# Optimization experiments

Hardware: AMD Instinct MI355X
Metric: run time of the kernel (lower is better)

## Reference

```python
import math
import jax, jax.numpy as jnp
from jax import lax
import numpy as np

D_MODEL = 1024
BATCH = 16
SEQ = 2048
DEPTH = 2
DEC_BATCH = 32
DEC_SEQ = 8
PAST_LEN = 16384

GLA_HEADS = 4
GLA_DK = D_MODEL // 2
GLA_DV = D_MODEL
GLA_DK_HEAD = GLA_DK // GLA_HEADS
GLA_DV_HEAD = GLA_DV // GLA_HEADS
GATE_RANK = 16
GATE_TAU = 16.0
GLA_CHUNK = 64
WINDOWS = (128, 512, 2048)
DILATIONS = (1, 4, 16)
N_GROUPS = 3
HEAD_DIM = 64
HEADS_PER_GROUP = D_MODEL // HEAD_DIM
KV_HEADS = 4
Q_PER_KV = HEADS_PER_GROUP // KV_HEADS
Q_BLOCK = 128
N_BUCKETS = 32
MAX_EXACT = 16
MAX_DISTANCE = 2048
D_FF = -(-8 * D_MODEL // (3 * 256)) * 256
EPS = 1e-6


def rmsnorm(x, g):
    x32 = x.astype(jnp.float32)
    y = x32 * lax.rsqrt(jnp.mean(x32 * x32, axis=-1, keepdims=True) + EPS)
    return (y * g.astype(jnp.float32)).astype(x.dtype)


def swiglu(u, w_gate_up, w_down):
    gate, up = jnp.split(u @ w_gate_up, 2, axis=-1)
    return (jax.nn.silu(gate) * up) @ w_down


def t5_buckets(dist):
    d = np.asarray(dist)
    large = MAX_EXACT + (np.log(np.maximum(d, 1) / MAX_EXACT) / np.log(MAX_DISTANCE / MAX_EXACT)
                         * (N_BUCKETS - MAX_EXACT)).astype(np.int64)
    large = np.minimum(large, N_BUCKETS - 1)
    return np.where(d < MAX_EXACT, d, large).astype(np.int32)


def gla_recurrence(q, k, v, g, s0):
    B, T, H, DK = q.shape
    DV = v.shape[-1]
    c = math.gcd(T, GLA_CHUNK)
    n = T // c

    def blocks(a):
        return a.astype(jnp.float32).reshape(B, n, c, H, a.shape[-1]).transpose(1, 0, 3, 2, 4)

    causal = jnp.tril(jnp.ones((c, c), dtype=bool))

    def step(s, inp):
        qc, kc, vc, gc = inp
        b = jnp.cumsum(gc, axis=2)
        o_inter = jnp.einsum('bhid,bhde->bhie', qc * jnp.exp(b), s)
        diff = b[:, :, :, None, :] - b[:, :, None, :, :]
        decay = jnp.exp(jnp.where(causal[:, :, None], diff, -jnp.inf))
        attn = jnp.sum(qc[:, :, :, None, :] * kc[:, :, None, :, :] * decay, axis=-1)
        o_intra = jnp.einsum('bhij,bhje->bhie', attn, vc)
        b_last = b[:, :, -1, :]
        s_new = jnp.exp(b_last)[..., None] * s + jnp.einsum(
            'bhjd,bhje->bhde', kc * jnp.exp(b_last[:, :, None, :] - b), vc)
        return s_new, o_inter + o_intra

    s, o = lax.scan(step, s0.astype(jnp.float32), (blocks(q), blocks(k), blocks(v), blocks(g)))
    o = o.transpose(1, 0, 3, 2, 4).reshape(B, T, H, DV)
    return o, s


def gla_mixer(u, s0, w_in, w_a2, b_a, g_onorm, w_o):
    B, T, _ = u.shape
    p = u @ w_in
    q, k, v, r, a = jnp.split(p, [GLA_DK, 2 * GLA_DK, 2 * GLA_DK + GLA_DV, 2 * GLA_DK + 2 * GLA_DV], axis=-1)
    q = q.reshape(B, T, GLA_HEADS, GLA_DK_HEAD) * GLA_DK_HEAD ** -0.5
    k = k.reshape(B, T, GLA_HEADS, GLA_DK_HEAD)
    v = v.reshape(B, T, GLA_HEADS, GLA_DV_HEAD)
    g = jax.nn.log_sigmoid((a @ w_a2 + b_a).astype(jnp.float32)) / GATE_TAU
    g = g.reshape(B, T, GLA_HEADS, GLA_DK_HEAD)
    o, s = gla_recurrence(q, k, v, g, s0)
    o = rmsnorm(o, g_onorm).astype(u.dtype).reshape(B, T, GLA_DV)
    o = o * jax.nn.silu(r)
    return o @ w_o, s.astype(u.dtype)


def dilated_group(q, kv, start, dil, n_keys, bias):
    Tq = q.shape[1]
    q_pos = start + jnp.arange(Tq)
    idx = q_pos[:, None] - dil * jnp.arange(n_keys)[None, :]
    valid = idx >= 0
    kvg = kv[:, jnp.maximum(idx, 0)]
    s = jnp.einsum('bqhgd,bqkhd->bqhgk', q, kvg[:, :, :, 0]).astype(jnp.float32) * HEAD_DIM ** -0.5
    s = jnp.where(valid[None, :, None, None, :], s + bias, -jnp.inf)
    m = jnp.max(s, axis=-1, keepdims=True)
    p = jnp.exp(s - m)
    l = jnp.sum(p, axis=-1, keepdims=True)
    o = jnp.einsum('bqhgk,bqkhd->bqhgd', (p / l).astype(kv.dtype), kvg[:, :, :, 1])
    lse = (m + jnp.log(l))[..., 0]
    return o, lse


def mix_groups(q, starts, kvs, biases):
    outs, lses = [], []
    for gi in range(N_GROUPS):
        o, lse = dilated_group(q[:, :, gi], kvs[gi], starts[gi], DILATIONS[gi],
                               WINDOWS[gi] // DILATIONS[gi] + 1, biases[gi])
        outs.append(o.astype(jnp.float32))
        lses.append(lse)
    w = jax.nn.softmax(jnp.stack(lses, axis=0), axis=0)
    o = jnp.sum(w[..., None] * jnp.stack(outs, axis=0), axis=0)
    return o.astype(q.dtype)


def dilated_mixer(u, kvs, starts, w_q, w_o, biases):
    B, T, _ = u.shape
    q = (u @ w_q).reshape(B, T, N_GROUPS, KV_HEADS, Q_PER_KV, HEAD_DIM)
    if starts is None:
        nblk = T // Q_BLOCK
        qb = q.reshape(B, nblk, Q_BLOCK, N_GROUPS, KV_HEADS, Q_PER_KV, HEAD_DIM).swapaxes(0, 1)

        def blk(args):
            qi, i = args
            start = i * Q_BLOCK
            return mix_groups(qi, (start,) * N_GROUPS, kvs, biases)

        o = lax.map(blk, (qb, jnp.arange(nblk)))
        o = o.swapaxes(0, 1).reshape(B, T, HEADS_PER_GROUP * HEAD_DIM)
    else:
        o = mix_groups(q, starts, kvs, biases).reshape(B, T, HEADS_PER_GROUP * HEAD_DIM)
    return o @ w_o


def trunk(x, gla_s0, win_past, norm_g, w_in_a, w_a2, b_a, g_onorm, w_o_a, g_kv, w_kv,
          w_q_b, w_o_b, rel_bias, w_gate_up, w_down):
    n_a = DEPTH // 2
    B, T, _ = x.shape
    biases = []
    for gi in range(N_GROUPS):
        nk = WINDOWS[gi] // DILATIONS[gi] + 1
        bk = jnp.asarray(t5_buckets(DILATIONS[gi] * np.arange(nk)))
        tab = rel_bias[bk][:, gi * HEADS_PER_GROUP:(gi + 1) * HEADS_PER_GROUP]
        biases.append(tab.T.reshape(KV_HEADS, Q_PER_KV, nk).astype(jnp.float32))
    h = x
    gla_states = []
    kvs, starts, win_new = None, None, None
    for l in range(DEPTH):
        if l < n_a:
            y, s = gla_mixer(rmsnorm(h, norm_g[l, 0]), gla_s0[l], w_in_a[l], w_a2[l], b_a[l],
                             g_onorm[l], w_o_a[l])
            gla_states.append(s)
        else:
            if l == n_a:
                kv = (rmsnorm(h, g_kv) @ w_kv).reshape(B, T, N_GROUPS, 2, KV_HEADS, HEAD_DIM)
                kvs, starts, win_new = [], [], []
                for gi in range(N_GROUPS):
                    new = kv[:, :, gi]
                    if win_past is None:
                        full, start = new, 0
                    else:
                        full = jnp.concatenate([win_past[gi].astype(new.dtype), new], axis=1)
                        start = win_past[gi].shape[1]
                    kvs.append(full)
                    starts.append(start)
                    win_new.append(full[:, full.shape[1] - min(WINDOWS[gi], full.shape[1]):])
            y = dilated_mixer(rmsnorm(h, norm_g[l, 0]), kvs, None if win_past is None else tuple(starts),
                              w_q_b[l - n_a], w_o_b[l - n_a], biases)
        h = h + rmsnorm(y, norm_g[l, 1])
        h = h + rmsnorm(swiglu(rmsnorm(h, norm_g[l, 2]), w_gate_up[l], w_down[l]), norm_g[l, 3])
    return h, jnp.stack(gla_states, axis=0), win_new


def setup_inputs(seed: int = 0) -> dict:
    key = jax.random.key(seed)
    ks = jax.random.split(key, 20)
    n_a = DEPTH // 2
    n_b = DEPTH - n_a
    f32 = jnp.float32
    nrm = lambda k, shp, sc: jax.random.normal(k, shp, f32) * sc
    x_prompt = nrm(ks[0], (BATCH, SEQ, D_MODEL), 1.0)
    x_sample = nrm(ks[1], (DEC_BATCH, DEC_SEQ, D_MODEL), 1.0)
    state_gla = nrm(ks[2], (n_a, DEC_BATCH, GLA_HEADS, GLA_DK_HEAD, GLA_DV_HEAD), 0.5)
    cache_win1 = nrm(ks[3], (DEC_BATCH, min(WINDOWS[0], PAST_LEN), 2, KV_HEADS, HEAD_DIM), 1.0)
    cache_win2 = nrm(ks[4], (DEC_BATCH, min(WINDOWS[1], PAST_LEN), 2, KV_HEADS, HEAD_DIM), 1.0)
    cache_win3 = nrm(ks[5], (DEC_BATCH, min(WINDOWS[2], PAST_LEN), 2, KV_HEADS, HEAD_DIM), 1.0)
    norm_g = 1.0 + nrm(ks[6], (DEPTH, 4, D_MODEL), 0.02)
    w_in_a = nrm(ks[7], (n_a, D_MODEL, 2 * GLA_DK + 2 * GLA_DV + GATE_RANK), D_MODEL ** -0.5)
    w_a2 = nrm(ks[8], (n_a, GATE_RANK, GLA_DK), GATE_RANK ** -0.5)
    b_a = nrm(ks[9], (n_a, GLA_DK), 0.1)
    g_onorm = 1.0 + nrm(ks[10], (n_a, GLA_DV_HEAD), 0.02)
    w_o_a = nrm(ks[11], (n_a, GLA_DV, D_MODEL), GLA_DV ** -0.5)
    g_kv = 1.0 + nrm(ks[12], (D_MODEL,), 0.02)
    w_kv = nrm(ks[13], (D_MODEL, N_GROUPS * 2 * KV_HEADS * HEAD_DIM), D_MODEL ** -0.5)
    w_q_b = nrm(ks[14], (n_b, D_MODEL, N_GROUPS * HEADS_PER_GROUP * HEAD_DIM), D_MODEL ** -0.5)
    w_o_b = nrm(ks[15], (n_b, HEADS_PER_GROUP * HEAD_DIM, D_MODEL), (HEADS_PER_GROUP * HEAD_DIM) ** -0.5)
    rel_bias = nrm(ks[16], (N_BUCKETS, N_GROUPS * HEADS_PER_GROUP), 0.1)
    w_gate_up = nrm(ks[17], (DEPTH, D_MODEL, 2 * D_FF), D_MODEL ** -0.5)
    w_down = nrm(ks[18], (DEPTH, D_FF, D_MODEL), D_FF ** -0.5)
    return {'x_prompt': x_prompt, 'x_sample': x_sample, 'state_gla': state_gla,
            'cache_win1': cache_win1, 'cache_win2': cache_win2, 'cache_win3': cache_win3,
            'norm_g': norm_g, 'w_in_a': w_in_a, 'w_a2': w_a2, 'b_a': b_a, 'g_onorm': g_onorm,
            'w_o_a': w_o_a, 'g_kv': g_kv, 'w_kv': w_kv, 'w_q_b': w_q_b, 'w_o_b': w_o_b,
            'rel_bias': rel_bias, 'w_gate_up': w_gate_up, 'w_down': w_down}


def reference(x_prompt, x_sample, state_gla, cache_win1, cache_win2, cache_win3, norm_g, w_in_a,
              w_a2, b_a, g_onorm, w_o_a, g_kv, w_kv, w_q_b, w_o_b, rel_bias, w_gate_up, w_down):
    n_a = DEPTH // 2
    s0_prompt = jnp.zeros((n_a, x_prompt.shape[0], GLA_HEADS, GLA_DK_HEAD, GLA_DV_HEAD), x_prompt.dtype)
    y_prompt, gla_prompt, win_prompt = trunk(
        x_prompt, s0_prompt, None, norm_g, w_in_a, w_a2, b_a, g_onorm, w_o_a, g_kv, w_kv,
        w_q_b, w_o_b, rel_bias, w_gate_up, w_down)
    y_sample, gla_sample, win_sample = trunk(
        x_sample, state_gla, (cache_win1, cache_win2, cache_win3), norm_g, w_in_a, w_a2, b_a,
        g_onorm, w_o_a, g_kv, w_kv, w_q_b, w_o_b, rel_bias, w_gate_up, w_down)
    return (y_prompt, y_sample, gla_prompt, win_prompt[0], win_prompt[1], win_prompt[2],
            gla_sample, win_sample[0], win_sample[1], win_sample[2])
```

## Files before the change

kernel.hip:

```cpp
#include <hip/hip_runtime.h>
#include <hip/hip_cooperative_groups.h>
#include <cstdio>
#include <cstdint>
namespace cg = cooperative_groups;
#ifndef GEMM_REP
#define GEMM_REP 1
#endif

constexpr int D = 1024, PB = 16, PT = 2048, SB = 32, ST = 8, PAST = 16384;
constexpr int NP = PB * PT;
constexpr int NS = SB * ST;
constexpr int MT = NP + NS;
constexpr int GH = 4, GDK = 128, GDV = 256, RANK = 16;
constexpr int NIN = 3088;
constexpr int NWIN = 3072;
constexpr int FF = 2816, NGU = 2 * FF;
constexpr int NKV = 1536, NQ = 3072, NKVQ = NKV + NQ;
constexpr int NKEYS = 129;
constexpr float EPS = 1e-6f;
constexpr size_t OFF_YP = 0, OFF_YS = 33554432, OFF_GLAP = 33816576, OFF_W1P = 35913728, OFF_W2P = 36962304, OFF_W3P = 41156608,
                 OFF_GLAS = 57933824, OFF_W1S = 62128128, OFF_W2S = 64225280, OFF_W3S = 72613888, OUT_TOTAL = 106168320;
constexpr size_t MiB = 1u << 20;
constexpr size_t WS_CTL = 0;
constexpr size_t WS_WIN = 1 * MiB;
// ... 243 lines not shown
        if constexpr (ALIGN_EPI) { if (wr == 0) PG8_BAR; }
        if constexpr (!Epi::AFTER_DRAIN) { E(acc, cur, wr, wc, fr, fq); S.done(cur); }
        if (!has_next) break;
#pragma unroll
        for (int a = 0; a < 2; ++a)
#pragma unroll
            for (int b = 0; b < 2; ++b)
#pragma unroll
                for (int m = 0; m < 4; ++m)
#pragma unroll
                    for (int n = 0; n < 2; ++n) acc[a][b][m][n] = (f32x4){0.f, 0.f, 0.f, 0.f};
        cur = nxt; cA = nA; cB = nB; ++ui;
        if constexpr (ALIGN_EPI) { if (wr == 1) PG8_BAR; }
    }
    PG8_WAIT_V(0);
    if constexpr (!ALIGN_EPI) { if (wr == 0) PG8_BAR; }
    PG8_BAR;
    if constexpr (Epi::AFTER_DRAIN) { E.fused(acc, cur, wr, wc, fr, fq, lds, wid, lane); S.done(cur); }
#undef PG8_SA
#undef PG8_SB
#undef PG8_STAGE
#undef PG8_LDA
#undef PG8_LDB
#undef PG8_MMA
#undef PG8_WAIT_V
#undef PG8_WAIT_L
#undef PG8_BAR
#undef PG8_SCHED
}
}
#ifndef GEMM_REP
#define GEMM_REP 1
#endif
#ifndef GLA_REP
#define GLA_REP 1
#endif
#ifndef ATT_REP
#define ATT_REP 1
#endif

__device__ __forceinline__ void transpose_item(const float* Wsrc, int ldsrc, const float* gain, float scale, bf16* dst, int lddst, LAS float* scr, int lane) {
#pragma unroll 8
    for (int i = 0; i < 32; ++i) { const int kk = 2 * i + (lane >> 5); const float gsc = gain ? gain[kk] * scale : scale; scr[kk * 33 + (lane & 31)] = Wsrc[(size_t)kk * ldsrc + (lane & 31)] * gsc; }
    asm volatile("s_waitcnt lgkmcnt(0)" ::: "memory");
    const int c = lane & 7;
#pragma unroll
    for (int j = 0; j < 4; ++j) { const int n = (lane >> 3) + 8 * j; const LAS float* s = scr + (8 * c) * 33 + n;
        u32x4 o; o.x = pk2(s[0 * 33], s[1 * 33]); o.y = pk2(s[2 * 33], s[3 * 33]); o.z = pk2(s[4 * 33], s[5 * 33]); o.w = pk2(s[6 * 33], s[7 * 33]);
        *(u32x4*)(dst + (size_t)n * lddst + 8 * c) = o; }
    asm volatile("s_waitcnt lgkmcnt(0)" ::: "memory");
}
__device__ __forceinline__ int t5_bucket(int d) {
    if (d < 16) return d;
    int v = 16 + (int)(log((double)d / 16.0) / log(128.0) * 16.0);
    return v < 31 ? v : 31;
}
struct In {
    const float *xp, *xs, *state, *c1, *c2, *c3, *norm_g, *w_in, *w_a2, *b_a, *gon, *w_o_a, *g_kv, *w_kv, *w_q, *w_o_b, *rel_bias, *w_gu, *w_down;
};
__device__ __forceinline__ void p0_prologue(LAS unsigned char* lds, const In& I, unsigned char* ws, float* out, int vcu, int G, int tid) {
    const int lane = tid & 63, wave = tid >> 6;
    LAS float* wa = (LAS float*)lds;
    LAS float* scr = (LAS float*)(lds + 65536 + wave * 8448);
    for (int i = tid; i < 1024 * 16; i += 512) { const int k = i >> 4, r = i & 15; wa[i] = I.w_in[(size_t)k * NIN + NWIN + r] * I.norm_g[k]; }
    __syncthreads();
    const int gw = vcu * NWAVES + wave, NGW = G * NWAVES;
// ... 118 lines not shown
            __syncthreads();
            for (int tt = 0; tt < nb; ++tt) {
                const float ve = sv[tt * 256 + e]; float acc = 0.f;
                const LAS f32x4* g4 = (const LAS f32x4*)(sg + tt * 128 + 64 * dh); const LAS f32x4* k4 = (const LAS f32x4*)(sk + tt * 128 + 64 * dh); const LAS f32x4* q4 = (const LAS f32x4*)(sq + tt * 128 + 64 * dh);
#pragma unroll
                for (int i4 = 0; i4 < 16; ++i4) { const f32x4 gg = g4[i4], kk = k4[i4], qq = q4[i4];
#pragma unroll
                    for (int c = 0; c < 4; ++c) { S[4 * i4 + c] = S[4 * i4 + c] * gg[c] + kk[c] * ve; acc += qq[c] * S[4 * i4 + c]; } }
                so[(tt * 2 + dh) * 256 + e] = acc;
            }
            __syncthreads();
            for (int tt = wave; tt < nb; tt += 8) {
                const int e0 = lane * 4; const f32x4 o0 = *(const LAS f32x4*)(so + (tt * 2 + 0) * 256 + e0), o1 = *(const LAS f32x4*)(so + (tt * 2 + 1) * 256 + e0);
                const f32x4 o = o0 + o1; const float ss = wave_sum((o[0] * o[0] + o[1] * o[1]) + (o[2] * o[2] + o[3] * o[3])); const float rstd = rsqrtf(ss * (1.f / 256.f) + EPS);
                const size_t row = (size_t)(row0 + t0 + tt); const u32x2 rr = *(const u32x2*)(P + row * NWIN + 2048 + h * 256 + e0); const f32x4 gn = *(const f32x4*)(I.gon + e0);
                const float r0 = bflo(rr.x), r1 = bfhi(rr.x), r2 = bflo(rr.y), r3 = bfhi(rr.y);
                u32x2 w; w.x = pk2(o[0] * rstd * gn[0] * silu_f(r0), o[1] * rstd * gn[1] * silu_f(r1)); w.y = pk2(o[2] * rstd * gn[2] * silu_f(r2), o[3] * rstd * gn[3] * silu_f(r3));
                *(u32x2*)(XB + row * D + h * 256 + e0) = w;
            }
        }
#pragma unroll
        for (int i = 0; i < 64; ++i) Sout[(size_t)(64 * dh + i) * 256 + e] = S[i];
    }
}

typedef short bf16x8 __attribute__((ext_vector_type(8)));
typedef short s16x4 __attribute__((ext_vector_type(4)));
typedef float f32x16 __attribute__((ext_vector_type(16)));
__device__ __forceinline__ s16x4 vtr(const LAS unsigned char* p) { return __builtin_bit_cast(s16x4, __builtin_amdgcn_ds_read_tr16_b64_v4i16((LAS s16x4*)p)); }

typedef float f32x4v __attribute__((ext_vector_type(4)));
__device__ __forceinline__ int qk_off(int t, int d) { return t * 272 + d * 2; }
__device__ __forceinline__ int r128_off(int r, int c) { return r * 144 + c * 2; }
__device__ __forceinline__ void gla_mfma_phase(LAS unsigned char* lds, const bf16* P, const float* Abuf, const In& I, float* out, bf16* XB, int vcu, int G, int tid) {
    const int lane = tid & 63, w = tid >> 6, r32 = lane & 31, h2 = lane >> 5, d = tid & 127, tq = tid >> 7;
    LAS unsigned char* QT = lds; LAS unsigned char* KT = lds + 17408; LAS unsigned char* KDT = lds + 34816; LAS unsigned char* AT = lds + 53248;
    LAS float* OST = (LAS float*)lds;
    LAS unsigned char* Vt = lds + 65536;
    LAS float* SA = (LAS float*)(lds + 98304);
    LAS float* TOT = (LAS float*)(lds + 102400);
    LAS float* DL = (LAS float*)(lds + 104448);
    LAS float* GL = (LAS float*)(lds + 104960);
    LAS float* SW2 = (LAS float*)(lds + 137728);
    const int vlane = ((lane >> 4) & 1) * 32 + (lane & 3) * 8 + ((lane & 15) >> 2) * 64;
    for (int u = vcu; u < 192; u += G) {
        int b, hh, T, row0; const float* S0; float* Sout;
        if (u < 64) { b = u >> 2; hh = u & 3; T = PT; row0 = b * PT; S0 = nullptr; Sout = out + OFF_GLAP + (size_t)(b * 4 + hh) * 32768; }
        else { const int su = u - 64; b = su >> 2; hh = su & 3; T = ST; row0 = NP + b * ST; S0 = I.state + (size_t)(b * 4 + hh) * 32768; Sout = out + OFF_GLAS + (size_t)(b * 4 + hh) * 32768; }
        __syncthreads();
        for (int i = tid; i < 2048; i += 512) SW2[i] = I.w_a2[(i >> 7) * 512 + hh * 128 + (i & 127)];
        if (tid < 128) SW2[2048 + tid] = I.b_a[hh * 128 + tid];
        f32x16 S[4];
#pragma unroll
        for (int db = 0; db < 4; ++db)
#pragma unroll
            for (int rg = 0; rg < 16; ++rg) S[db][rg] = S0 ? S0[(size_t)(32 * db + (rg & 3) + 8 * (rg >> 2) + 4 * h2) * 256 + 32 * w + r32] : 0.f;
#pragma unroll 1
        for (int t0 = 0; t0 < T; t0 += 64) {
            const int nv = (T - t0) < 64 ? (T - t0) : 64; const size_t rbase = (size_t)(row0 + t0);
            __syncthreads();
            for (int i = tid; i < 1024; i += 512) SA[i] = (i >> 4) < nv ? Abuf[(rbase + (i >> 4)) * 16 + (i & 15)] : 0.f;
            for (int q = tid; q < 2048; q += 512) { const int n = q >> 5, ch = q & 31; u32x4 v = {0u, 0u, 0u, 0u};
                if (n < nv) v = *(const u32x4*)(P + (rbase + n) * NWIN + 1024 + hh * 256 + ch * 8);
                *(LAS u32x4*)(Vt + ((n >> 3) * 8 + (ch >> 2)) * 512 + (n & 7) * 64 + (ch & 3) * 16) = v; }
            __syncthreads();
            float run = 0.f;
#pragma unroll 2
            for (int i = 0; i < 16; ++i) { const int tt = 16 * tq + i; float x = SW2[2048 + d];
                const LAS f32x4v* a4 = (const LAS f32x4v*)(SA + tt * 16);
#pragma unroll
                for (int q = 0; q < 4; ++q) { const f32x4v av = a4[q]; x += av[0] * SW2[(4 * q) * 128 + d] + av[1] * SW2[(4 * q + 1) * 128 + d] + av[2] * SW2[(4 * q + 2) * 128 + d] + av[3] * SW2[(4 * q + 3) * 128 + d]; }
                const float ls = fminf(x, 0.f) - __logf(1.f + __expf(-fabsf(x)));
                run += (tt < nv) ? ls * (1.f / 16.f) : 0.f; GL[tt * 128 + d] = run; }
            TOT[tq * 128 + d] = run;
            __syncthreads();
            float pre = 0.f, blast = 0.f;
#pragma unroll
            for (int q = 0; q < 4; ++q) { const float tv = TOT[q * 128 + d]; blast += tv; if (q < tq) pre += tv; }
            const float dl = __expf(blast);
            if (tq == 0) DL[d] = dl;
            unsigned kdp[8];
#pragma unroll
            for (int i = 0; i < 16; i += 2) {
                const int tt = 16 * tq + i; const bool ok0 = tt < nv, ok1 = tt + 1 < nv;
                const bf16* pr0 = P + (rbase + (ok0 ? tt : 0)) * NWIN + hh * 128 + d; const bf16* pr1 = P + (rbase + (ok1 ? tt + 1 : 0)) * NWIN + hh * 128 + d;
                const float q0 = ok0 ? bf2f(pr0[0]) : 0.f, k0 = ok0 ? bf2f(pr0[512]) : 0.f, q1 = ok1 ? bf2f(pr1[0]) : 0.f, k1 = ok1 ? bf2f(pr1[512]) : 0.f;
                const float b0 = pre + GL[tt * 128 + d], b1 = pre + GL[(tt + 1) * 128 + d];
                const float qt0 = q0 * __expf(b0), qt1 = q1 * __expf(b1), kt0 = k0 * __expf(-b0), kt1 = k1 * __expf(-b1);
                *(LAS unsigned short*)(QT + qk_off(tt, d)) = (unsigned short)(pk2(qt0, 0.f) & 0xffffu); *(LAS unsigned short*)(QT + qk_off(tt + 1, d)) = (unsigned short)(pk2(qt1, 0.f) & 0xffffu);
                *(LAS unsigned short*)(KT + qk_off(tt, d)) = (unsigned short)(pk2(kt0, 0.f) & 0xffffu); *(LAS unsigned short*)(KT + qk_off(tt + 1, d)) = (unsigned short)(pk2(kt1, 0.f) & 0xffffu);
                kdp[i >> 1] = pk2(kt0 * dl, kt1 * dl); }
            { u32x4 k0 = {kdp[0], kdp[1], kdp[2], kdp[3]}, k1 = {kdp[4], kdp[5], kdp[6], kdp[7]};
              *(LAS u32x4*)(KDT + r128_off(d, 16 * tq)) = k0; *(LAS u32x4*)(KDT + r128_off(d, 16 * tq + 8)) = k1; }
            __syncthreads();
#pragma unroll
            for (int tt2 = 0; tt2 < 2; ++tt2) { const int Tl = 2 * w + tt2, ti = Tl >> 2, tj = Tl & 3; const int lr = lane & 15, kq = lane >> 4;
                f32x4v acc = {0.f, 0.f, 0.f, 0.f};
                if (ti >= tj) {
#pragma unroll
                    for (int ks = 0; ks < 4; ++ks) { const bf16x8 a = *(const LAS bf16x8*)(QT + qk_off(16 * ti + lr, 32 * ks + 8 * kq)); const bf16x8 bb = *(const LAS bf16x8*)(KT + qk_off(16 * tj + lr, 32 * ks + 8 * kq));
                        acc = __builtin_amdgcn_mfma_f32_16x16x32_bf16(a, bb, acc, 0, 0, 0); } }
#pragma unroll
                for (int rg = 0; rg < 4; ++rg) { const int i = 16 * ti + 4 * kq + rg, j = 16 * tj + lr; const float v = (j <= i) ? acc[rg] : 0.f;
                    *(LAS unsigned short*)(AT + r128_off(i, j)) = (unsigned short)(pk2(v, 0.f) & 0xffffu); } }
            __syncthreads();
            f32x16 o0 = {0.f, 0.f, 0.f, 0.f, 0.f, 0.f, 0.f, 0.f, 0.f, 0.f, 0.f, 0.f, 0.f, 0.f, 0.f, 0.f}, o1 = o0;
#pragma unroll
            for (int db = 0; db < 4; ++db)
#pragma unroll
                for (int s = 0; s < 2; ++s) {
                    u32x4 sw; sw.x = pk2(S[db][8 * s + 0], S[db][8 * s + 1]); sw.y = pk2(S[db][8 * s + 2], S[db][8 * s + 3]); sw.z = pk2(S[db][8 * s + 4], S[db][8 * s + 5]); sw.w = pk2(S[db][8 * s + 6], S[db][8 * s + 7]);
                    const bf16x8 sb = __builtin_bit_cast(bf16x8, sw);
                    const int dd = 32 * db + 16 * s + 4 * h2;
                    const u32x2 a00 = *(const LAS u32x2*)(QT + qk_off(r32, dd)), a01 = *(const LAS u32x2*)(QT + qk_off(r32, dd + 8));
                    const u32x2 a10 = *(const LAS u32x2*)(QT + qk_off(32 + r32, dd)), a11 = *(const LAS u32x2*)(QT + qk_off(32 + r32, dd + 8));
                    const u32x4 A0 = {a00.x, a00.y, a01.x, a01.y}, A1 = {a10.x, a10.y, a11.x, a11.y};
                    o0 = __builtin_amdgcn_mfma_f32_32x32x16_bf16(__builtin_bit_cast(bf16x8, A0), sb, o0, 0, 0, 0);
                    o1 = __builtin_amdgcn_mfma_f32_32x32x16_bf16(__builtin_bit_cast(bf16x8, A1), sb, o1, 0, 0, 0);
                    __builtin_amdgcn_sched_barrier(0);
                }
            bf16x8 vf[4];
#pragma unroll
            for (int ks = 0; ks < 4; ++ks) { const LAS unsigned char* vb = Vt + ((2 * ks + h2) * 8 + w) * 512 + vlane; const s16x4 x0 = vtr(vb), x1 = vtr(vb + 256);
                vf[ks] = (bf16x8){x0[0], x0[1], x0[2], x0[3], x1[0], x1[1], x1[2], x1[3]}; }
#pragma unroll
            for (int ks = 0; ks < 4; ++ks) {
                if (ks < 2) { const bf16x8 a = *(const LAS bf16x8*)(AT + r128_off(r32, 16 * ks + 8 * h2)); o0 = __builtin_amdgcn_mfma_f32_32x32x16_bf16(a, vf[ks], o0, 0, 0, 0); }
                { const bf16x8 a = *(const LAS bf16x8*)(AT + r128_off(32 + r32, 16 * ks + 8 * h2)); o1 = __builtin_amdgcn_mfma_f32_32x32x16_bf16(a, vf[ks], o1, 0, 0, 0); } }
            __builtin_amdgcn_sched_barrier(0);
#pragma unroll
            for (int db = 0; db < 4; ++db) {
                __builtin_amdgcn_sched_barrier(0);
#pragma unroll
                for (int rq = 0; rq < 4; ++rq) { const f32x4v dv = *(const LAS f32x4v*)(DL + 32 * db + 8 * rq + 4 * h2);
                    S[db][4 * rq + 0] *= dv[0]; S[db][4 * rq + 1] *= dv[1]; S[db][4 * rq + 2] *= dv[2]; S[db][4 * rq + 3] *= dv[3]; }
#pragma unroll
                for (int ks = 0; ks < 4; ++ks) { const bf16x8 a = *(const LAS bf16x8*)(KDT + r128_off(32 * db + r32, 16 * ks + 8 * h2)); S[db] = __builtin_amdgcn_mfma_f32_32x32x16_bf16(a, vf[ks], S[db], 0, 0, 0); } }
            __syncthreads();
#pragma unroll
            for (int rg = 0; rg < 16; ++rg) { const int i = (rg & 3) + 8 * (rg >> 2) + 4 * h2; OST[i * 256 + 32 * w + r32] = o0[rg]; OST[(32 + i) * 256 + 32 * w + r32] = o1[rg]; }
            __syncthreads();
#pragma unroll 1
            for (int ii = 0; ii < 8; ++ii) { const int i = 8 * w + ii; if (i >= nv) break;
                const f32x4v o = *(const LAS f32x4v*)(OST + i * 256 + 4 * lane); const float ss = wave_sum((o[0] * o[0] + o[1] * o[1]) + (o[2] * o[2] + o[3] * o[3])); const float rstd = rsqrtf(ss * (1.f / 256.f) + EPS);
                const size_t row = rbase + i; const u32x2 rr = *(const u32x2*)(P + row * NWIN + 2048 + hh * 256 + 4 * lane); const f32x4v gn = *(const f32x4v*)(I.gon + 4 * lane);
                u32x2 ww; ww.x = pk2(o[0] * rstd * gn[0] * silu_f(bflo(rr.x)), o[1] * rstd * gn[1] * silu_f(bfhi(rr.x))); ww.y = pk2(o[2] * rstd * gn[2] * silu_f(bflo(rr.y)), o[3] * rstd * gn[3] * silu_f(bfhi(rr.y)));
                *(u32x2*)(XB + row * D + hh * 256 + 4 * lane) = ww; }
        }
#pragma unroll
        for (int db = 0; db < 4; ++db)
#pragma unroll
            for (int rg = 0; rg < 16; ++rg) Sout[(size_t)(32 * db + (rg & 3) + 8 * (rg >> 2) + 4 * h2) * 256 + 32 * w + r32] = S[db][rg];
    }
    __syncthreads();
}

__device__ __forceinline__ void attn_simple_phase(LAS unsigned char* lds, const bf16* Qb, const bf16* KV, const In& I, const float* biasT, bf16* XB, int vcu, int G, int tid, int row_lo, int row_hi) {
    const int lane = tid & 63, wave = tid >> 6; const int gw = vcu * NWAVES + wave, NGW = G * NWAVES;
    LAS float* sqw = (LAS float*)(lds + wave * 10240);
    LAS float* sp = sqw + 256;
    for (int task = gw + row_lo * 4; task < row_hi * 4; task += NGW) {
        const int row = task >> 2, kvh = task & 3; const bool prompt = row < NP;
        const int b = prompt ? (row >> 11) : ((row - NP) >> 3), t = prompt ? (row & 2047) : ((row - NP) & 7);
#pragma unroll
        for (int g = 0; g < 3; ++g) {
            const int dil = g == 0 ? 1 : (g == 1 ? 4 : 16), Wg = g == 0 ? 128 : (g == 1 ? 512 : 2048); const float* cache = g == 0 ? I.c1 : (g == 1 ? I.c2 : I.c3);
            asm volatile("s_waitcnt lgkmcnt(0)" ::: "memory");
#pragma unroll
            for (int i = 0; i < 4; ++i) sqw[lane + 64 * i] = bf2f(Qb[(size_t)row * NQ + g * 1024 + kvh * 256 + lane + 64 * i]);
            asm volatile("s_waitcnt lgkmcnt(0)" ::: "memory");
#pragma unroll 1
            for (int rd = 0; rd < 3; ++rd) {
                const int j = rd * 64 + lane; bool valid = j < NKEYS; const bf16* kb = nullptr; const float* kf = nullptr;
                if (prompt) { const int idx = t - dil * j; valid = valid && idx >= 0; kb = KV + (size_t)(b * PT + (idx < 0 ? 0 : idx)) * NKV + g * 512 + kvh * 64; }
                else { const int idf = Wg + t - dil * j; if (idf >= Wg) kb = KV + (size_t)(NP + b * ST + (idf - Wg)) * NKV + g * 512 + kvh * 64; else kf = cache + ((size_t)(b * Wg + (idf < 0 ? 0 : idf)) * 2) * 256 + kvh * 64; }
                float d0 = 0.f, d1 = 0.f, d2 = 0.f, d3 = 0.f;
                if (valid) {
#pragma unroll 1
                    for (int c = 0; c < 8; ++c) { float kv[8];
                        if (kb) { const u32x4 w = *(const u32x4*)(kb + c * 8); kv[0] = bflo(w.x); kv[1] = bfhi(w.x); kv[2] = bflo(w.y); kv[3] = bfhi(w.y); kv[4] = bflo(w.z); kv[5] = bfhi(w.z); kv[6] = bflo(w.w); kv[7] = bfhi(w.w); }
                        else { const f32x4 w0 = *(const f32x4*)(kf + c * 8), w1 = *(const f32x4*)(kf + c * 8 + 4); kv[0] = w0[0]; kv[1] = w0[1]; kv[2] = w0[2]; kv[3] = w0[3]; kv[4] = w1[0]; kv[5] = w1[1]; kv[6] = w1[2]; kv[7] = w1[3]; }
// ... 98 lines not shown
                            const s16x4 a0 = vtr(vb), a1 = vtr(vb + 1024), c0 = vtr(vb + 512), c1 = vtr(vb + 1536);
                            const bf16x8 va = {a0[0], a0[1], a0[2], a0[3], a1[0], a1[1], a1[2], a1[3]}, vc = {c0[0], c0[1], c0[2], c0[3], c1[0], c1[1], c1[2], c1[3]};
                            O0 = __builtin_amdgcn_mfma_f32_32x32x16_bf16(va, pb, O0, 0, 0, 0);
                            O1 = __builtin_amdgcn_mfma_f32_32x32x16_bf16(vc, pb, O1, 0, 0, 0);
                        }
                    }
                }
                bf16* srow = SCR + qrow * D + hd * 64 + 4 * h; float* lrow = LST + (qrow * 16 + hd) * 2;
                if (gi > 0) {
                    const float mp = lrow[0], lp = lrow[1]; const float mn = fmaxf(m, mp), fa = exp2f(mp - mn), fb = exp2f(m - mn);
                    l = l * fb + lp * fa; m = mn;
#pragma unroll
                    for (int rq = 0; rq < 4; ++rq) { const u32x2 w0 = *(const u32x2*)(srow + 8 * rq), w1 = *(const u32x2*)(srow + 32 + 8 * rq);
                        O0[4 * rq + 0] = O0[4 * rq + 0] * fb + bflo(w0.x) * fa; O0[4 * rq + 1] = O0[4 * rq + 1] * fb + bfhi(w0.x) * fa; O0[4 * rq + 2] = O0[4 * rq + 2] * fb + bflo(w0.y) * fa; O0[4 * rq + 3] = O0[4 * rq + 3] * fb + bfhi(w0.y) * fa;
                        O1[4 * rq + 0] = O1[4 * rq + 0] * fb + bflo(w1.x) * fa; O1[4 * rq + 1] = O1[4 * rq + 1] * fb + bfhi(w1.x) * fa; O1[4 * rq + 2] = O1[4 * rq + 2] * fb + bflo(w1.y) * fa; O1[4 * rq + 3] = O1[4 * rq + 3] * fb + bfhi(w1.y) * fa; }
                }
                if (gi < 2) {
                    if (h == 0) { lrow[0] = m; lrow[1] = l; }
#pragma unroll
                    for (int rq = 0; rq < 4; ++rq) { u32x2 w0, w1; w0.x = pk2(O0[4 * rq], O0[4 * rq + 1]); w0.y = pk2(O0[4 * rq + 2], O0[4 * rq + 3]); w1.x = pk2(O1[4 * rq], O1[4 * rq + 1]); w1.y = pk2(O1[4 * rq + 2], O1[4 * rq + 3]);
                        *(u32x2*)(srow + 8 * rq) = w0; *(u32x2*)(srow + 32 + 8 * rq) = w1; }
                } else {
                    const float li = 1.f / l; bf16* orow = XB + qrow * D + hd * 64 + 4 * h;
#pragma unroll
                    for (int rq = 0; rq < 4; ++rq) { u32x2 w0, w1; w0.x = pk2(O0[4 * rq] * li, O0[4 * rq + 1] * li); w0.y = pk2(O0[4 * rq + 2] * li, O0[4 * rq + 3] * li); w1.x = pk2(O1[4 * rq] * li, O1[4 * rq + 1] * li); w1.y = pk2(O1[4 * rq + 2] * li, O1[4 * rq + 3] * li);
                        *(u32x2*)(orow + 8 * rq) = w0; *(u32x2*)(orow + 32 + 8 * rq) = w1; }
                }
            }
        }
    }
    __syncthreads();
}

struct Args { const float* in[19]; float* out; unsigned char* ws; int ph_lo, ph_hi; };
__global__ void __launch_bounds__(NWAVES * 64, 2) fwd(Args a) {
    extern __shared__ __attribute__((aligned(16))) unsigned char lds_raw[];
    LAS unsigned char* lds = (LAS unsigned char*)lds_raw;
    cg::grid_group grid = cg::this_grid();
    const int tid = threadIdx.x, G = gridDim.x; const int bx = blockIdx.x; const int vcu = (G % 8 == 0) ? (bx % 8) * (G / 8) + bx / 8 : bx;
    In I; I.xp = a.in[0]; I.xs = a.in[1]; I.state = a.in[2]; I.c1 = a.in[3]; I.c2 = a.in[4]; I.c3 = a.in[5]; I.norm_g = a.in[6]; I.w_in = a.in[7]; I.w_a2 = a.in[8]; I.b_a = a.in[9]; I.gon = a.in[10];
    I.w_o_a = a.in[11]; I.g_kv = a.in[12]; I.w_kv = a.in[13]; I.w_q = a.in[14]; I.w_o_b = a.in[15]; I.rel_bias = a.in[16]; I.w_gu = a.in[17]; I.w_down = a.in[18];
    unsigned char* ws = a.ws; float* out = a.out;
    bf16* XB0 = (bf16*)(ws + WS_XB0); bf16* XB1 = (bf16*)(ws + WS_XB1); bf16* BIG = (bf16*)(ws + WS_BIG); float* Y = (float*)(ws + WS_YKV); bf16* KVb = (bf16*)(ws + WS_YKV);
    float* Abuf = (float*)(ws + WS_ABUF); float* biasT = (float*)(ws + WS_BIAS); float* LST = (float*)(ws + WS_LST); float* H = out;
    const int lo = a.ph_lo, hi = a.ph_hi;
#define IN(k) (lo <= (k) && (k) < hi)
#define SEAM(k) do { if (IN(k) && IN((k) + 1)) grid.sync(); } while (0)

    if (IN(0)) { p0_prologue(lds, I, ws, out, vcu, G, tid); } SEAM(0);
    if (IN(1)) { pg8::Gemm g{XB0, (const bf16*)(ws + WS_WIN), MT, NWIN, D}; pg8::StaticOrder S; S.init(MT, NWIN, G, bx); pg8::EpiBf16 E{BIG, NWIN};
                 pg8::gemm_phase<pg8::EpiBf16, pg8::StaticOrder, true, true>(lds, g, S, E); } SEAM(1);
    if (IN(2)) { for (int rep_ = 0; rep_ < GLA_REP; ++rep_) gla_mfma_phase(lds, BIG, Abuf, I, out, XB0, vcu, G, tid); } SEAM(2);
    if (IN(3)) { pg8::Gemm g{XB0, (const bf16*)(ws + WS_WOA), MT, D, D}; pg8::StaticOrder S; S.init(MT, D, G, bx); pg8::EpiF32 E{Y, D};
                 pg8::gemm_phase<pg8::EpiF32, pg8::StaticOrder, true, true>(lds, g, S, E); } SEAM(3);
    if (IN(4)) { rownorm_phase(Y, I.xp, I.xs, I.norm_g + 1 * 1024, H, XB1, vcu, G, tid); } SEAM(4);
    if (IN(5)) { pg8::Gemm g{XB1, (const bf16*)(ws + WS_WGU0), MT, NGU, D}; pg8::StaticOrder S; S.init(MT, NGU, G, bx); pg8::EpiSwiGLU E{BIG, FF};
                 pg8::gemm_phase<pg8::EpiSwiGLU, pg8::StaticOrder, true, true>(lds, g, S, E); } SEAM(5);
    if (IN(6)) { pg8::Gemm g{BIG, (const bf16*)(ws + WS_WD0), MT, D, FF}; pg8::StaticOrder S; S.init(MT, D, G, bx); pg8::EpiF32 E{Y, D};
                 pg8::gemm_phase<pg8::EpiF32, pg8::StaticOrder, true, true>(lds, g, S, E); } SEAM(6);
    if (IN(7)) { rownorm_phase(Y, H, H + (size_t)NP * D, I.norm_g + 3 * 1024, H, XB0, vcu, G, tid); } SEAM(7);
    if (IN(8)) { pg8::Gemm g{XB0, (const bf16*)(ws + WS_WKVQ), MT, NKVQ, D}; pg8::StaticOrder S; S.init(MT, NKVQ, G, bx); pg8::EpiKVQ E{KVb, BIG, out};
                 pg8::gemm_phase<pg8::EpiKVQ, pg8::StaticOrder, true, true>(lds, g, S, E); } SEAM(8);
    if (IN(9)) { for (int rep_ = 0; rep_ < ATT_REP; ++rep_) { attn_mfma_phase(lds, BIG, KVb, biasT, XB0, LST, XB1, vcu, G, tid); attn_simple_phase(lds, BIG, KVb, I, biasT, XB1, vcu, G, tid, NP, MT); } } SEAM(9);
    if (IN(10)) { pg8::Gemm g{XB1, (const bf16*)(ws + WS_WOB), MT, D, D}; pg8::StaticOrder S; S.init(MT, D, G, bx); pg8::EpiF32 E{Y, D};
                  pg8::gemm_phase<pg8::EpiF32, pg8::StaticOrder, true, true>(lds, g, S, E); } SEAM(10);
    if (IN(11)) { rownorm_phase(Y, H, H + (size_t)NP * D, I.norm_g + 5 * 1024, H, XB0, vcu, G, tid); } SEAM(11);
    if (IN(12)) { pg8::Gemm g{XB0, (const bf16*)(ws + WS_WGU1), MT, NGU, D}; pg8::StaticOrder S; S.init(MT, NGU, G, bx); pg8::EpiSwiGLU E{BIG, FF};
                  pg8::gemm_phase<pg8::EpiSwiGLU, pg8::StaticOrder, true, true>(lds, g, S, E); } SEAM(12);
    if (IN(13)) { pg8::Gemm g{BIG, (const bf16*)(ws + WS_WD1), MT, D, FF}; pg8::StaticOrder S; S.init(MT, D, G, bx); pg8::EpiF32 E{Y, D};
                  pg8::gemm_phase<pg8::EpiF32, pg8::StaticOrder, true, true>(lds, g, S, E); } SEAM(13);
    if (IN(14)) { rownorm_phase(Y, H, H + (size_t)NP * D, I.norm_g + 7 * 1024, H, nullptr, vcu, G, tid); }
#undef IN
#undef SEAM
}

#ifndef ONE_LAUNCH
#define ONE_LAUNCH 1
#endif
extern "C" void kernel_launch(void* const* d_in, const int* in_sizes, int n_in, void* d_out, int out_size, void* d_ws, size_t ws_size, hipStream_t stream) {
    static int grid = 0;
    if (grid == 0) {
        if (n_in != 19 || (size_t)out_size != OUT_TOTAL || ws_size < WS_END) { fprintf(stderr, "kernel_launch: unexpected shapes: n_in %d out %d ws %zu (need %zu)\n", n_in, out_size, ws_size, (size_t)WS_END); grid = -1; return; }
        int dev = 0, cus = 0, per_cu = 0;
        if (hipGetDevice(&dev) != hipSuccess || hipDeviceGetAttribute(&cus, hipDeviceAttributeMultiprocessorCount, dev) != hipSuccess) { grid = -1; return; }
        if (hipFuncSetAttribute((const void*)fwd, hipFuncAttributeMaxDynamicSharedMemorySize, LDS_BYTES) != hipSuccess) { fprintf(stderr, "kernel_launch: hipFuncSetAttribute failed\n"); grid = -1; return; }
        if (hipOccupancyMaxActiveBlocksPerMultiprocessor(&per_cu, (const void*)fwd, NWAVES * 64, LDS_BYTES) != hipSuccess || per_cu < 1) { fprintf(stderr, "kernel_launch: occupancy query says %d blocks per CU\n", per_cu); (void)hipGetLastError(); per_cu = 1; }
        grid = cus;
        if (grid > 256) grid = 256;
    }
    if (grid < 0) return;
    Args a{};
    for (int i = 0; i < 19; ++i) a.in[i] = (const float*)d_in[i];
    a.out = (float*)d_out; a.ws = (unsigned char*)d_ws;
#if ONE_LAUNCH
    a.ph_lo = 0; a.ph_hi = NPHASE;
    void* args[] = {&a};
    hipError_t e = hipLaunchCooperativeKernel((const void*)fwd, dim3(grid), dim3(NWAVES * 64), args, LDS_BYTES, stream);
    if (e != hipSuccess) fprintf(stderr, "cooperative launch failed: %s (grid %d)\n", hipGetErrorString(e), grid);
#else
    for (int ph = 0; ph < NPHASE; ++ph) { a.ph_lo = ph; a.ph_hi = ph + 1; hipLaunchKernelGGL(fwd, dim3(grid), dim3(NWAVES * 64), LDS_BYTES, stream, a); }
#endif
}
```

Measured before the change: 4.092 ms.

## Add hierarchical XCD grid barrier and prefetch GLA chunk inputs into registers

Phase boundaries after the prologue now use a custom two-level barrier built on global atomics. Blocks first synchronise within their XCD, then one representative per XCD joins a top-level counter, replacing cooperative grid.sync and aiming to cut cross-die synchronisation cost. The GLA phase now register-prefetches the next chunk's gate, V, Q and K rows while the current chunk computes. It stages Q/K in LDS instead of reading them scalar from global memory, and batches the output-gate loads. The change adds a per-launch memset of the control area, timeout-based spin escapes that could silently break barrier correctness, and REP/SYNC_EXTRA probe knobs.

```diff
diff --git a/kernel.hip b/kernel.hip
--- a/kernel.hip
+++ b/kernel.hip
@@ -299,6 +299,15 @@
 #ifndef GEMM_REP
 #define GEMM_REP 1
 #endif
+#ifndef PRO_REP
+#define PRO_REP 1
+#endif
+#ifndef SYNC_EXTRA
+#define SYNC_EXTRA 0
+#endif
+#ifndef SATT_REP
+#define SATT_REP 1
+#endif
 #ifndef GLA_REP
 #define GLA_REP 1
 #endif
@@ -483,8 +492,7 @@
 typedef float f32x4v __attribute__((ext_vector_type(4)));
 __device__ __forceinline__ int qk_off(int t, int d) { return t * 272 + d * 2; }
 __device__ __forceinline__ int r128_off(int r, int c) { return r * 144 + c * 2; }
-__device__ __forceinline__ void gla_mfma_phase(LAS unsigned char* lds, const bf16* P, const float* Abuf, const In& I, float* out, bf16* XB, int vcu, int G, int tid) {
-    const int lane = tid & 63, w = tid >> 6, r32 = lane & 31, h2 = lane >> 5, d = tid & 127, tq = tid >> 7;
+__device__ __forceinline__ void gla_mfma_phase(LAS unsigned char* lds, const bf16* P, const float* Abuf, const In& I, float* out, bf16* XB, int vcu, int G, int tid0) {
     LAS unsigned char* QT = lds; LAS unsigned char* KT = lds + 17408; LAS unsigned char* KDT = lds + 34816; LAS unsigned char* AT = lds + 53248;
     LAS float* OST = (LAS float*)lds;
     LAS unsigned char* Vt = lds + 65536;
@@ -493,27 +501,42 @@
     LAS float* DL = (LAS float*)(lds + 104448);
     LAS float* GL = (LAS float*)(lds + 104960);
     LAS float* SW2 = (LAS float*)(lds + 137728);
-    const int vlane = ((lane >> 4) & 1) * 32 + (lane & 3) * 8 + ((lane & 15) >> 2) * 64;
     for (int u = vcu; u < 192; u += G) {
         int b, hh, T, row0; const float* S0; float* Sout;
         if (u < 64) { b = u >> 2; hh = u & 3; T = PT; row0 = b * PT; S0 = nullptr; Sout = out + OFF_GLAP + (size_t)(b * 4 + hh) * 32768; }
         else { const int su = u - 64; b = su >> 2; hh = su & 3; T = ST; row0 = NP + b * ST; S0 = I.state + (size_t)(b * 4 + hh) * 32768; Sout = out + OFF_GLAS + (size_t)(b * 4 + hh) * 32768; }
+        int tid = tid0; asm volatile("" : "+v"(tid));
+        int lane = tid & 63, w = tid >> 6, r32 = lane & 31, h2 = lane >> 5;
         __syncthreads();
         for (int i = tid; i < 2048; i += 512) SW2[i] = I.w_a2[(i >> 7) * 512 + hh * 128 + (i & 127)];
         if (tid < 128) SW2[2048 + tid] = I.b_a[hh * 128 + tid];
+        const f32x4v gn = *(const f32x4v*)(I.gon + 4 * lane);
         f32x16 S[4];
 #pragma unroll
         for (int db = 0; db < 4; ++db)
 #pragma unroll
             for (int rg = 0; rg < 16; ++rg) S[db][rg] = S0 ? S0[(size_t)(32 * db + (rg & 3) + 8 * (rg >> 2) + 4 * h2) * 256 + 32 * w + r32] : 0.f;
+        float pa[2]; u32x4 pv[4], pq[2], pk[2];
+#define GLA_PREFETCH(T0_) do { const int nv_ = (T - (T0_)) < 64 ? (T - (T0_)) : 64; const size_t rb_ = (size_t)(row0 + (T0_)); \
+            _Pragma("unroll") for (int j_ = 0; j_ < 2; ++j_) { const int i_ = tid + 512 * j_; pa[j_] = (i_ >> 4) < nv_ ? Abuf[(rb_ + (i_ >> 4)) * 16 + (i_ & 15)] : 0.f; } \
+            _Pragma("unroll") for (int j_ = 0; j_ < 4; ++j_) { const int q_ = tid + 512 * j_, n_ = q_ >> 5, ch_ = q_ & 31; pv[j_] = (u32x4){0u, 0u, 0u, 0u}; if (n_ < nv_) pv[j_] = *(const u32x4*)(P + (rb_ + n_) * NWIN + 1024 + hh * 256 + ch_ * 8); } \
+            _Pragma("unroll") for (int j_ = 0; j_ < 2; ++j_) { const int q_ = tid + 512 * j_, n_ = q_ >> 4, ch_ = q_ & 15; pq[j_] = (u32x4){0u, 0u, 0u, 0u}; pk[j_] = pq[j_]; \
+                if (n_ < nv_) { const bf16* s_ = P + (rb_ + n_) * NWIN + hh * 128 + ch_ * 8; pq[j_] = *(const u32x4*)s_; pk[j_] = *(const u32x4*)(s_ + 512); } } } while (0)
+        GLA_PREFETCH(0);
 #pragma unroll 1
         for (int t0 = 0; t0 < T; t0 += 64) {
             const int nv = (T - t0) < 64 ? (T - t0) : 64; const size_t rbase = (size_t)(row0 + t0);
-            __syncthreads();
-            for (int i = tid; i < 1024; i += 512) SA[i] = (i >> 4) < nv ? Abuf[(rbase + (i >> 4)) * 16 + (i & 15)] : 0.f;
-            for (int q = tid; q < 2048; q += 512) { const int n = q >> 5, ch = q & 31; u32x4 v = {0u, 0u, 0u, 0u};
-                if (n < nv) v = *(const u32x4*)(P + (rbase + n) * NWIN + 1024 + hh * 256 + ch * 8);
-                *(LAS u32x4*)(Vt + ((n >> 3) * 8 + (ch >> 2)) * 512 + (n & 7) * 64 + (ch & 3) * 16) = v; }
+            tid = tid0; asm volatile("" : "+v"(tid));
+            lane = tid & 63; w = tid >> 6; r32 = lane & 31; h2 = lane >> 5; const int d = tid & 127, tq = tid >> 7;
+            const int vlane = ((lane >> 4) & 1) * 32 + (lane & 3) * 8 + ((lane & 15) >> 2) * 64;
+            __syncthreads();
+#pragma unroll
+            for (int j = 0; j < 2; ++j) SA[tid + 512 * j] = pa[j];
+#pragma unroll
+            for (int j = 0; j < 4; ++j) { const int q = tid + 512 * j, n = q >> 5, ch = q & 31; *(LAS u32x4*)(Vt + ((n >> 3) * 8 + (ch >> 2)) * 512 + (n & 7) * 64 + (ch & 3) * 16) = pv[j]; }
+#pragma unroll
+            for (int j = 0; j < 2; ++j) { const int q = tid + 512 * j, n = q >> 4, ch = q & 15; *(LAS u32x4*)(QT + n * 272 + ch * 16) = pq[j]; *(LAS u32x4*)(KT + n * 272 + ch * 16) = pk[j]; }
+            if (t0 + 64 < T) GLA_PREFETCH(t0 + 64);
             __syncthreads();
             float run = 0.f;
 #pragma unroll 2
@@ -533,9 +556,9 @@
             unsigned kdp[8];
 #pragma unroll
             for (int i = 0; i < 16; i += 2) {
-                const int tt = 16 * tq + i; const bool ok0 = tt < nv, ok1 = tt + 1 < nv;
-                const bf16* pr0 = P + (rbase + (ok0 ? tt : 0)) * NWIN + hh * 128 + d; const bf16* pr1 = P + (rbase + (ok1 ? tt + 1 : 0)) * NWIN + hh * 128 + d;
-                const float q0 = ok0 ? bf2f(pr0[0]) : 0.f, k0 = ok0 ? bf2f(pr0[512]) : 0.f, q1 = ok1 ? bf2f(pr1[0]) : 0.f, k1 = ok1 ? bf2f(pr1[512]) : 0.f;
+                const int tt = 16 * tq + i;
+                const float q0 = bf2f(*(const LAS unsigned short*)(QT + qk_off(tt, d))), q1 = bf2f(*(const LAS unsigned short*)(QT + qk_off(tt + 1, d)));
+                const float k0 = bf2f(*(const LAS unsigned short*)(KT + qk_off(tt, d))), k1 = bf2f(*(const LAS unsigned short*)(KT + qk_off(tt + 1, d)));
                 const float b0 = pre + GL[tt * 128 + d], b1 = pre + GL[(tt + 1) * 128 + d];
                 const float qt0 = q0 * __expf(b0), qt1 = q1 * __expf(b1), kt0 = k0 * __expf(-b0), kt1 = k1 * __expf(-b1);
                 *(LAS unsigned short*)(QT + qk_off(tt, d)) = (unsigned short)(pk2(qt0, 0.f) & 0xffffu); *(LAS unsigned short*)(QT + qk_off(tt + 1, d)) = (unsigned short)(pk2(qt1, 0.f) & 0xffffu);
@@ -591,13 +614,18 @@
 #pragma unroll
             for (int rg = 0; rg < 16; ++rg) { const int i = (rg & 3) + 8 * (rg >> 2) + 4 * h2; OST[i * 256 + 32 * w + r32] = o0[rg]; OST[(32 + i) * 256 + 32 * w + r32] = o1[rg]; }
             __syncthreads();
-#pragma unroll 1
-            for (int ii = 0; ii < 8; ++ii) { const int i = 8 * w + ii; if (i >= nv) break;
-                const f32x4v o = *(const LAS f32x4v*)(OST + i * 256 + 4 * lane); const float ss = wave_sum((o[0] * o[0] + o[1] * o[1]) + (o[2] * o[2] + o[3] * o[3])); const float rstd = rsqrtf(ss * (1.f / 256.f) + EPS);
-                const size_t row = rbase + i; const u32x2 rr = *(const u32x2*)(P + row * NWIN + 2048 + hh * 256 + 4 * lane); const f32x4v gn = *(const f32x4v*)(I.gon + 4 * lane);
-                u32x2 ww; ww.x = pk2(o[0] * rstd * gn[0] * silu_f(bflo(rr.x)), o[1] * rstd * gn[1] * silu_f(bfhi(rr.x))); ww.y = pk2(o[2] * rstd * gn[2] * silu_f(bflo(rr.y)), o[3] * rstd * gn[3] * silu_f(bfhi(rr.y)));
-                *(u32x2*)(XB + row * D + hh * 256 + 4 * lane) = ww; }
+            u32x2 rpre[8];
+#pragma unroll
+            for (int ii = 0; ii < 8; ++ii) { const int i = 8 * w + ii; rpre[ii] = (u32x2){0u, 0u}; if (i < nv) rpre[ii] = *(const u32x2*)(P + (rbase + i) * NWIN + 2048 + hh * 256 + 4 * lane); }
+#pragma unroll
+            for (int ii = 0; ii < 8; ++ii) { const int i = 8 * w + ii;
+                if (i < nv) {
+                    const f32x4v o = *(const LAS f32x4v*)(OST + i * 256 + 4 * lane); const float ss = wave_sum((o[0] * o[0] + o[1] * o[1]) + (o[2] * o[2] + o[3] * o[3])); const float rstd = rsqrtf(ss * (1.f / 256.f) + EPS);
+                    const size_t row = rbase + i; const u32x2 rr = rpre[ii];
+                    u32x2 ww; ww.x = pk2(o[0] * rstd * gn[0] * silu_f(bflo(rr.x)), o[1] * rstd * gn[1] * silu_f(bfhi(rr.x))); ww.y = pk2(o[2] * rstd * gn[2] * silu_f(bflo(rr.y)), o[3] * rstd * gn[3] * silu_f(bfhi(rr.y)));
+                    *(u32x2*)(XB + row * D + hh * 256 + 4 * lane) = ww; } }
         }
+        tid = tid0; lane = tid & 63; w = tid >> 6; r32 = lane & 31; h2 = lane >> 5;
 #pragma unroll
         for (int db = 0; db < 4; ++db)
 #pragma unroll
@@ -762,6 +790,74 @@
     __syncthreads();
 }
 
+#define XB_TMO      128
+#define XB_XCNT(j)  (256  + 64 * (j))
+#define XB_XSUB(j)  (1280 + 64 * (j))
+#define XB_XGEN(j)  (2304 + 64 * (j))
+#define XB_TOP      3328
+#define XB_TOPGEN   3392
+#define XCD_BAR_WORDS 3456
+#define XB_SPIN_CAP (1u << 18)
+
+__device__ __forceinline__ unsigned xb_ld(unsigned* p)              { return __hip_atomic_load(p, __ATOMIC_RELAXED, __HIP_MEMORY_SCOPE_AGENT); }
+__device__ __forceinline__ unsigned xb_add(unsigned* p, unsigned v) { return __hip_atomic_fetch_add(p, v, __ATOMIC_RELAXED, __HIP_MEMORY_SCOPE_AGENT); }
+__device__ __forceinline__ unsigned xb_xcc_id() { return (unsigned)__builtin_amdgcn_s_getreg((3 << 11) | 20) & 0xFu; }
+#define XB_SPIN(cond, bar) do { unsigned _sp = 0; while (cond) { __builtin_amdgcn_s_sleep(1); \
+    if ((++_sp & 255u) == 0u) { if (xb_ld(&(bar)[XB_TMO])) break; if (_sp > XB_SPIN_CAP) { atomicAdd(&(bar)[XB_TMO], 1u); break; } } } } while (0)
+
+struct XcdBarrier {
+    unsigned* bar; unsigned x;
+    volatile LAS unsigned* st;
+};
+
+__device__ __forceinline__ XcdBarrier xcd_barrier_post(unsigned* bar, volatile LAS unsigned* st) {
+    XcdBarrier b; b.bar = bar; b.x = xb_xcc_id(); b.st = st;
+    if (threadIdx.x == 0) (void)xb_add(&bar[XB_XCNT(b.x)], 1u);
+    return b;
+}
+__device__ __forceinline__ void xcd_barrier_complete(unsigned* bar, unsigned x, unsigned& nloc, unsigned& nx) {
+    const unsigned G = gridDim.x * gridDim.y * gridDim.z;
+    unsigned sum, cnt, mine, sp = 0u;
+    for (;;) {
+        sum = 0u; cnt = 0u; mine = 0u;
+#pragma unroll
+        for (unsigned j = 0; j < 16; ++j) { const unsigned c = xb_ld(&bar[XB_XCNT(j)]); sum += c; cnt += (c > 0u) ? 1u : 0u; mine = (j == x) ? c : mine; }
+        if (sum == G) break;
+        __builtin_amdgcn_s_sleep(1);
+        if ((++sp & 255u) == 0u) { if (xb_ld(&bar[XB_TMO])) break; if (sp > XB_SPIN_CAP) { atomicAdd(&bar[XB_TMO], 1u); break; } }
+    }
+    nloc = mine > 0u ? mine : 1u; nx = cnt > 0u ? cnt : 1u;
+}
+
+__device__ __forceinline__ void xcd_barrier(const XcdBarrier& b) {
+    asm volatile("s_waitcnt vmcnt(0)" ::: "memory");
+    __syncthreads();
+    if (threadIdx.x == 0) {
+        unsigned* bar = b.bar;
+        __builtin_amdgcn_s_waitcnt(0);
+        unsigned nloc = b.st[0], nx = b.st[1];
+        if (nloc == 0u) { xcd_barrier_complete(bar, b.x, nloc, nx); b.st[0] = nloc; b.st[1] = nx; }
+        const unsigned old = xb_add(&bar[XB_XSUB(b.x)], 1u);
+        const unsigned gen = old / nloc;
+        if (old + 1u == (gen + 1u) * nloc) {
+            __builtin_amdgcn_fence(__ATOMIC_RELEASE, "agent");
+            asm volatile("s_waitcnt vmcnt(0)" ::: "memory");
+            const unsigned og = xb_add(&bar[XB_TOP], 1u);
+            const unsigned tg = og / nx;
+            if (og + 1u == (tg + 1u) * nx) xb_add(&bar[XB_TOPGEN], 1u);
+            else XB_SPIN(xb_ld(&bar[XB_TOPGEN]) == tg, bar);
+            __builtin_amdgcn_fence(__ATOMIC_ACQUIRE, "agent");
+            xb_add(&bar[XB_XGEN(b.x)], 1u);
+            asm volatile("s_waitcnt vmcnt(0)" ::: "memory");
+        } else {
+            XB_SPIN(xb_ld(&bar[XB_XGEN(b.x)]) == gen, bar);
+            __builtin_amdgcn_fence(__ATOMIC_ACQUIRE, "agent");
+            asm volatile("s_waitcnt vmcnt(0)" ::: "memory");
+        }
+    }
+    __syncthreads();
+}
+
 struct Args { const float* in[19]; float* out; unsigned char* ws; int ph_lo, ph_hi; };
 __global__ void __launch_bounds__(NWAVES * 64, 2) fwd(Args a) {
     extern __shared__ __attribute__((aligned(16))) unsigned char lds_raw[];
@@ -774,10 +870,15 @@
     bf16* XB0 = (bf16*)(ws + WS_XB0); bf16* XB1 = (bf16*)(ws + WS_XB1); bf16* BIG = (bf16*)(ws + WS_BIG); float* Y = (float*)(ws + WS_YKV); bf16* KVb = (bf16*)(ws + WS_YKV);
     float* Abuf = (float*)(ws + WS_ABUF); float* biasT = (float*)(ws + WS_BIAS); float* LST = (float*)(ws + WS_LST); float* H = out;
     const int lo = a.ph_lo, hi = a.ph_hi;
+    volatile LAS unsigned* MISC = (volatile LAS unsigned*)(lds + LDS_BYTES - 512);
+    if (tid < 128) MISC[tid] = 0u;
+    __syncthreads();
+    XcdBarrier bar = xcd_barrier_post((unsigned*)(ws + WS_CTL) + 1024, MISC + 8);
 #define IN(k) (lo <= (k) && (k) < hi)
-#define SEAM(k) do { if (IN(k) && IN((k) + 1)) grid.sync(); } while (0)
-
-    if (IN(0)) { p0_prologue(lds, I, ws, out, vcu, G, tid); } SEAM(0);
+#define SEAM(k) do { if (IN(k) && IN((k) + 1)) { if ((k) == 0) grid.sync(); else xcd_barrier(bar); } } while (0)
+
+    if (IN(0)) { for (int rep_ = 0; rep_ < PRO_REP; ++rep_) { p0_prologue(lds, I, ws, out, vcu, G, tid); __syncthreads(); } } SEAM(0);
+    for (int rep_ = 0; rep_ < SYNC_EXTRA; ++rep_) grid.sync();
     if (IN(1)) { pg8::Gemm g{XB0, (const bf16*)(ws + WS_WIN), MT, NWIN, D}; pg8::StaticOrder S; S.init(MT, NWIN, G, bx); pg8::EpiBf16 E{BIG, NWIN};
                  pg8::gemm_phase<pg8::EpiBf16, pg8::StaticOrder, true, true>(lds, g, S, E); } SEAM(1);
     if (IN(2)) { for (int rep_ = 0; rep_ < GLA_REP; ++rep_) gla_mfma_phase(lds, BIG, Abuf, I, out, XB0, vcu, G, tid); } SEAM(2);
@@ -791,7 +892,7 @@
     if (IN(7)) { rownorm_phase(Y, H, H + (size_t)NP * D, I.norm_g + 3 * 1024, H, XB0, vcu, G, tid); } SEAM(7);
     if (IN(8)) { pg8::Gemm g{XB0, (const bf16*)(ws + WS_WKVQ), MT, NKVQ, D}; pg8::StaticOrder S; S.init(MT, NKVQ, G, bx); pg8::EpiKVQ E{KVb, BIG, out};
                  pg8::gemm_phase<pg8::EpiKVQ, pg8::StaticOrder, true, true>(lds, g, S, E); } SEAM(8);
-    if (IN(9)) { for (int rep_ = 0; rep_ < ATT_REP; ++rep_) { attn_mfma_phase(lds, BIG, KVb, biasT, XB0, LST, XB1, vcu, G, tid); attn_simple_phase(lds, BIG, KVb, I, biasT, XB1, vcu, G, tid, NP, MT); } } SEAM(9);
+    if (IN(9)) { for (int rep_ = 0; rep_ < ATT_REP; ++rep_) attn_mfma_phase(lds, BIG, KVb, biasT, XB0, LST, XB1, vcu, G, tid); for (int rep_ = 0; rep_ < SATT_REP; ++rep_) { attn_simple_phase(lds, BIG, KVb, I, biasT, XB1, vcu, G, tid, NP, MT); __syncthreads(); } } SEAM(9);
     if (IN(10)) { pg8::Gemm g{XB1, (const bf16*)(ws + WS_WOB), MT, D, D}; pg8::StaticOrder S; S.init(MT, D, G, bx); pg8::EpiF32 E{Y, D};
                   pg8::gemm_phase<pg8::EpiF32, pg8::StaticOrder, true, true>(lds, g, S, E); } SEAM(10);
     if (IN(11)) { rownorm_phase(Y, H, H + (size_t)NP * D, I.norm_g + 5 * 1024, H, XB0, vcu, G, tid); } SEAM(11);
@@ -819,6 +920,7 @@
         if (grid > 256) grid = 256;
     }
     if (grid < 0) return;
+    if (hipMemsetAsync((char*)d_ws + WS_CTL, 0, 65536, stream) != hipSuccess) { fprintf(stderr, "kernel_launch: hipMemsetAsync failed\n"); return; }
     Args a{};
     for (int i = 0; i < 19; ++i) a.in[i] = (const float*)d_in[i];
     a.out = (float*)d_out; a.ws = (unsigned char*)d_ws;
```

New measurement: 3.426 ms. 1.19x faster.
